# Kernel optimization log

Hardware: AMD Instinct MI355X
Metric: run time of the kernel (lower is better)

Reference implementation:

```python
"""Two-layer hybrid decoder trunk (interleaved token mixers, post-norm DeepNorm, adaLN conditioning).

Layer i uses token mixer (i mod 2): 0 -> forgetting attention (FoX), 1 -> sliding-window GQA with
learned attention sinks and partial rotary. Every token mixer is followed by a gated ConvFFN channel
mixer. Every sub-layer is x <- LayerNorm(alpha * x + (1 + gate) * F(x * (1 + scale) + shift)), where
(shift, scale, gate) come from the per-sequence conditioning vector c.

Inputs:  x (BATCH, SEQ, D_MODEL) f32, c (BATCH, D_MODEL) f32, positions (BATCH, SEQ) int32, weights.
Output:  (BATCH, SEQ, D_MODEL).
"""
import jax, jax.numpy as jnp
from jax import lax

D_MODEL = 2048
BATCH = 8
SEQ = 2048
DEPTH = 2

N_MIXERS = 2
N_FOX = (DEPTH + 1) // 2
N_SWA = DEPTH // 2
Q_BLOCK = 128

FOX_HEADS = 16
FOX_HEAD_DIM = D_MODEL // FOX_HEADS
FOX_WIDTH = FOX_HEADS * FOX_HEAD_DIM

SWA_HEAD_DIM = 64
SWA_Q_HEADS = D_MODEL // SWA_HEAD_DIM
SWA_KV_HEADS = SWA_Q_HEADS // 8
SWA_GROUP = SWA_Q_HEADS // SWA_KV_HEADS
SWA_WINDOW = 128
ROPE_THETA = 500000.0
ROPE_DIM = SWA_HEAD_DIM // 4

D_FF = 5632
CONV_WIDTH = 3

DEEPNORM_ALPHA = (2.0 * DEPTH) ** 0.25
DEEPNORM_BETA = (8.0 * DEPTH) ** -0.25
LN_EPS = 1e-5
ADA_SCALE = 0.2
MAX_POS_OFFSET = 4096


def layer_norm(x, g, b):
    xf = x.astype(jnp.float32)
    mu = jnp.mean(xf, axis=-1, keepdims=True)
    var = jnp.mean(jnp.square(xf - mu), axis=-1, keepdims=True)
    y = (xf - mu) * lax.rsqrt(var + LN_EPS)
    return (y * g.astype(jnp.float32) + b.astype(jnp.float32)).astype(x.dtype)


def rope_partial(t, pos):
    inv_freq = ROPE_THETA ** (-jnp.arange(0, ROPE_DIM, 2, dtype=jnp.float32) / ROPE_DIM)
    ang = pos.astype(jnp.float32)[..., None] * inv_freq
    cos = jnp.cos(ang)[:, :, None, :]
    sin = jnp.sin(ang)[:, :, None, :]
    tr = t[..., :ROPE_DIM].astype(jnp.float32)
    t1, t2 = tr[..., :ROPE_DIM // 2], tr[..., ROPE_DIM // 2:]
    rot = jnp.concatenate([t1 * cos - t2 * sin, t2 * cos + t1 * sin], axis=-1)
    return jnp.concatenate([rot.astype(t.dtype), t[..., ROPE_DIM:]], axis=-1)


def fox_attention(h, w_in, b_f, w_o):
    """Forgetting attention: softmax(q k^T / sqrt(d) + C_t - C_s) v, C = cumsum log sigmoid(forget logits)."""
    B, S, _ = h.shape
    H, dh = FOX_HEADS, FOX_HEAD_DIM
    proj = h @ w_in
    q = proj[..., :FOX_WIDTH].reshape(B, S, H, dh)
    k = proj[..., FOX_WIDTH:2 * FOX_WIDTH].reshape(B, S, H, dh)
    v = proj[..., 2 * FOX_WIDTH:3 * FOX_WIDTH].reshape(B, S, H, dh)
    f_logit = proj[..., 3 * FOX_WIDTH:] + b_f
    log_f = jax.nn.log_sigmoid(f_logit.astype(jnp.float32))
    cum = jnp.cumsum(log_f, axis=1).transpose(0, 2, 1)
    nb = S // Q_BLOCK
    q_blocks = q.reshape(B, nb, Q_BLOCK, H, dh).transpose(1, 0, 2, 3, 4)
    cq_blocks = cum.reshape(B, H, nb, Q_BLOCK).transpose(2, 0, 1, 3)
    key_pos = jnp.arange(S)
    scale = FOX_HEAD_DIM ** -0.5

    def one_block(args):
        qb, cqb, bi = args
        s = jnp.einsum('bqhd,bkhd->bhqk', qb, k).astype(jnp.float32) * scale
        s = s + cqb[..., None] - cum[:, :, None, :]
        q_pos = bi * Q_BLOCK + jnp.arange(Q_BLOCK)
        causal = key_pos[None, :] <= q_pos[:, None]
        s = jnp.where(causal, s, -jnp.inf)
        p = jax.nn.softmax(s, axis=-1).astype(v.dtype)
        return jnp.einsum('bhqk,bkhd->bqhd', p, v)

    o = lax.map(one_block, (q_blocks, cq_blocks, jnp.arange(nb)))
    o = o.transpose(1, 0, 2, 3, 4).reshape(B, S, FOX_WIDTH)
    return o @ w_o


def swa_attention(h, pos, w_in, sinks, w_o):
    """Causal sliding-window GQA (window 128) with per-head sink logits, banded 128-blocks."""
    B, S, _ = h.shape
    Hq, Hk, G, dh = SWA_Q_HEADS, SWA_KV_HEADS, SWA_GROUP, SWA_HEAD_DIM
    proj = h @ w_in
    q = proj[..., :Hq * dh].reshape(B, S, Hq, dh)
    k = proj[..., Hq * dh:(Hq + Hk) * dh].reshape(B, S, Hk, dh)
    v = proj[..., (Hq + Hk) * dh:].reshape(B, S, Hk, dh)
    q = rope_partial(q, pos)
    k = rope_partial(k, pos)
    nb = S // Q_BLOCK
    qb = q.reshape(B, nb, Q_BLOCK, Hk, G, dh)

    def band(t):
        tb = t.reshape(B, nb, Q_BLOCK, Hk, dh)
        prev = jnp.concatenate([jnp.zeros_like(tb[:, :1]), tb[:, :-1]], axis=1)
        return jnp.concatenate([prev, tb], axis=2)

    kb, vb = band(k), band(v)
    s = jnp.einsum('bnqhgd,bnkhd->bnhgqk', qb, kb).astype(jnp.float32) * (dh ** -0.5)
    qi = jnp.arange(Q_BLOCK)[:, None]
    kj = jnp.arange(2 * Q_BLOCK)[None, :]
    rel = qi + Q_BLOCK - kj
    key_abs = (jnp.arange(nb) * Q_BLOCK)[:, None] - Q_BLOCK + kj
    mask = (rel >= 0)[None] & (rel < SWA_WINDOW)[None] & (key_abs[:, None, :] >= 0)
    s = jnp.where(mask[None, :, None, None], s, -jnp.inf)
    sink = jnp.broadcast_to(sinks.astype(jnp.float32).reshape(1, 1, Hk, G, 1, 1), s.shape[:-1] + (1,))
    p = jax.nn.softmax(jnp.concatenate([s, sink], axis=-1), axis=-1)[..., :-1].astype(v.dtype)
    o = jnp.einsum('bnhgqk,bnkhd->bnqhgd', p, vb).reshape(B, S, Hq * dh)
    return o @ w_o


def conv_ffn(h, w_up, conv_w, conv_b, w_down):
    """Gated MLP with causal depthwise conv (width 3) between up-projection and SiLU gate."""
    S = h.shape[1]
    u = h @ w_up
    up = jnp.pad(u, ((0, 0), (CONV_WIDTH - 1, 0), (0, 0)))
    u = sum(up[:, j:j + S] * conv_w[j] for j in range(CONV_WIDTH)) + conv_b
    g, val = u[..., :D_FF], u[..., D_FF:]
    return (jax.nn.silu(g) * val) @ w_down


def setup_inputs(seed: int = 0) -> dict:
    key = jax.random.key(seed)
    ks = jax.random.split(key, 20)
    f32 = jnp.float32
    n = lambda k, shape, s: (jax.random.normal(k, shape, f32) * s)
    D = D_MODEL
    x = n(ks[0], (BATCH, SEQ, D), 1.0)
    c = n(ks[1], (BATCH, D), 1.0)
    offset = jax.random.randint(ks[2], (BATCH, 1), 0, MAX_POS_OFFSET, dtype=jnp.int32)
    positions = (offset + jnp.arange(SEQ, dtype=jnp.int32)[None, :]).astype(jnp.int32)
    fox_w_in = n(ks[3], (N_FOX, D, 3 * FOX_WIDTH + FOX_HEADS), D ** -0.5)
    fox_b_f = n(ks[4], (N_FOX, FOX_HEADS), 0.1)
    fox_w_o = n(ks[5], (N_FOX, FOX_WIDTH, D), FOX_WIDTH ** -0.5 * DEEPNORM_BETA)
    swa_w_in = n(ks[6], (N_SWA, D, (SWA_Q_HEADS + 2 * SWA_KV_HEADS) * SWA_HEAD_DIM), D ** -0.5)
    swa_sinks = n(ks[7], (N_SWA, SWA_Q_HEADS), 0.5)
    swa_w_o = n(ks[8], (N_SWA, SWA_Q_HEADS * SWA_HEAD_DIM, D), (SWA_Q_HEADS * SWA_HEAD_DIM) ** -0.5 * DEEPNORM_BETA)
    ada_w = n(ks[9], (DEPTH, D, 6 * D), ADA_SCALE * D ** -0.5)
    ada_b = n(ks[10], (DEPTH, 6 * D), 0.02)
    ffn_w_up = n(ks[11], (DEPTH, D, 2 * D_FF), D ** -0.5)
    ffn_conv_w = n(ks[12], (DEPTH, CONV_WIDTH, 2 * D_FF), CONV_WIDTH ** -0.5)
    ffn_conv_b = n(ks[13], (DEPTH, 2 * D_FF), 0.02)
    ffn_w_down = n(ks[14], (DEPTH, D_FF, D), D_FF ** -0.5 * DEEPNORM_BETA)
    ln_mix_g = 1.0 + n(ks[15], (DEPTH, D), 0.02)
    ln_mix_b = n(ks[16], (DEPTH, D), 0.02)
    ln_ffn_g = 1.0 + n(ks[17], (DEPTH, D), 0.02)
    ln_ffn_b = n(ks[18], (DEPTH, D), 0.02)
    return {"x": x, "c": c, "positions": positions,
            "fox_w_in": fox_w_in, "fox_b_f": fox_b_f, "fox_w_o": fox_w_o,
            "swa_w_in": swa_w_in, "swa_sinks": swa_sinks, "swa_w_o": swa_w_o,
            "ada_w": ada_w, "ada_b": ada_b,
            "ffn_w_up": ffn_w_up, "ffn_conv_w": ffn_conv_w, "ffn_conv_b": ffn_conv_b, "ffn_w_down": ffn_w_down,
            "ln_mix_g": ln_mix_g, "ln_mix_b": ln_mix_b, "ln_ffn_g": ln_ffn_g, "ln_ffn_b": ln_ffn_b}


def reference(x, c, positions, fox_w_in, fox_b_f, fox_w_o, swa_w_in, swa_sinks, swa_w_o,
              ada_w, ada_b, ffn_w_up, ffn_conv_w, ffn_conv_b, ffn_w_down,
              ln_mix_g, ln_mix_b, ln_ffn_g, ln_ffn_b):
    c_act = jax.nn.silu(c)
    for i in range(DEPTH):
        mod = c_act @ ada_w[i] + ada_b[i]
        sh1, sc1, g1, sh2, sc2, g2 = jnp.split(mod[:, None, :], 6, axis=-1)
        h = x * (1.0 + sc1) + sh1
        j = i // N_MIXERS
        if i % N_MIXERS == 0:
            y = fox_attention(h, fox_w_in[j], fox_b_f[j], fox_w_o[j])
        else:
            y = swa_attention(h, positions, swa_w_in[j], swa_sinks[j], swa_w_o[j])
        x = layer_norm(DEEPNORM_ALPHA * x + (1.0 + g1) * y, ln_mix_g[i], ln_mix_b[i])
        h = x * (1.0 + sc2) + sh2
        y = conv_ffn(h, ffn_w_up[i], ffn_conv_w[i], ffn_conv_b[i], ffn_w_down[i])
        x = layer_norm(DEEPNORM_ALPHA * x + (1.0 + g2) * y, ln_ffn_g[i], ln_ffn_b[i])
    return x
```

## Files before the change

### kernel.hip

```cpp
#include <hip/hip_runtime.h>
#include <hip/hip_cooperative_groups.h>
#include <cstdio>
#include <cstdint>
#include <cmath>
namespace cg = cooperative_groups;
__device__ __forceinline__ int opaque_tid() { int t = threadIdx.x; asm volatile("" : "+v"(t)); return t & 511; }
namespace pg8 {
#define PG8_LAS __attribute__((address_space(3)))
typedef unsigned short bf16_t;
typedef short bf16x8 __attribute__((ext_vector_type(8)));
typedef float f32x4 __attribute__((ext_vector_type(4)));
typedef unsigned u32x4 __attribute__((ext_vector_type(4)));
typedef unsigned u32x2 __attribute__((ext_vector_type(2)));
constexpr int BM = 256, BK = 64, HALF = 128, HTB = HALF * BK * 2  , STAGE_BYTES = 8 * HTB, NXCD = 8, WGM = 8;

__host__ __device__ __forceinline__ int lds_byte(int r, int c) { const int st = (r >> 4) * 2 + (c >> 5), rr = r & 15, cc = c & 31, ob = rr * 64 + cc * 2; return st * 1024 + (ob ^ (((ob >> 9) & 1) << 5)); }
__host__ __device__ __forceinline__ void stage_rc(int b, int& R, int& C) { const int st = b / 1024, sb = b % 1024, swz = sb ^ (((sb >> 9) & 1) << 5); R = (st >> 1) * 16 + swz / 64; C = (st & 1) * 32 + (swz % 64) / 2; }
__host__ __device__ __forceinline__ int perm32(int rho) { const int n = rho >> 4, i = rho & 15; return 8 * (i >> 2) + 4 * n + (i & 3); }

struct Unit { int pm, pn; };
struct Gemm { const bf16_t* A; const bf16_t* Bt; int M, N, K; };

struct StaticOrder {
    int nM, nN, nwg, G, c;
    __host__ __device__ void init(int M, int N, int G_, int c_) { nM = M / BM; nN = N / BM; nwg = nM * nN; G = G_; c = c_; }
    __host__ __device__ bool next(int i, Unit& u) const {
        const long L = (long)i * G + c; if (L >= nwg) return false;
        int wgid = (int)L; { const int q = nwg / NXCD, r = nwg % NXCD, xcd = wgid % NXCD, off = wgid / NXCD; wgid = (xcd < r ? xcd * (q + 1) : r * (q + 1) + (xcd - r) * q) + off; }
        const int nig = WGM * nN, gid = wgid / nig, fm = gid * WGM, gsz = (nM - fm) < WGM ? (nM - fm) : WGM;
        u.pm = fm + ((wgid % nig) % gsz); u.pn = (wgid % nig) / gsz; return true;
    }
    __device__ __forceinline__ void a_ready(const Unit&) const {}
    __device__ __forceinline__ void done(const Unit&) const {}
};

__device__ __forceinline__ unsigned cvt_pk_bf16(float lo, float hi) { unsigned r; asm volatile("v_cvt_pk_bf16_f32 %0, %1, %2" : "=v"(r) : "v"(lo), "v"(hi)); return r; }
struct EpiBf16 {
    static constexpr bool PERM = true, AFTER_DRAIN = false;
    bf16_t* O; int ldc; int split_cols; size_t split_stride;
    __device__ __forceinline__ void operator()(const f32x4 (&acc)[2][2][4][2], const Unit& u, int wr, int wc, int fr, int fq) const {
        const int row0 = u.pm * BM + wr * 64 + fr; int colt = u.pn * BM; bf16_t* base = O;
        if (split_cols) { const int t = colt / split_cols; base += (size_t)t * split_stride; colt -= t * split_cols; }
        const int col0 = colt + wc * 32 + 8 * fq;
#pragma unroll
        for (int ai = 0; ai < 2; ++ai)
#pragma unroll
            for (int m = 0; m < 4; ++m) { bf16_t* rowp = base + (size_t)(row0 + ai * HALF + m * 16) * ldc + col0;
#pragma unroll
                for (int bj = 0; bj < 2; ++bj) { const f32x4 v0 = acc[ai][bj][m][0], v1 = acc[ai][bj][m][1];
                    u32x4 w; w.x = cvt_pk_bf16(v0[0], v0[1]); w.y = cvt_pk_bf16(v0[2], v0[3]); w.z = cvt_pk_bf16(v1[0], v1[1]); w.w = cvt_pk_bf16(v1[2], v1[3]);
                    *(u32x4*)(rowp + bj * HALF) = w; } }
    }
};
struct EpiZ {
    static constexpr bool PERM = false, AFTER_DRAIN = false;
    const float* xres; float* z; const float* gate; float alpha;
    __device__ __forceinline__ void operator()(const f32x4 (&acc)[2][2][4][2], const Unit& u, int wr, int wc, int fr, int fq) const {
        const float* gv = gate + (size_t)(u.pm >> 3) * 12288;
        const int col0 = u.pn * BM + wc * 32 + 4 * fq;
        f32x4 g[2][2];
#pragma unroll
        for (int bj = 0; bj < 2; ++bj)
#pragma unroll
            for (int n = 0; n < 2; ++n) g[bj][n] = *(const f32x4*)(gv + col0 + bj * HALF + n * 16) + 1.0f;
#pragma unroll
        for (int ai = 0; ai < 2; ++ai)
#pragma unroll
            for (int m = 0; m < 4; ++m) { const size_t off = (size_t)(u.pm * BM + ai * HALF + wr * 64 + m * 16 + fr) * 2048 + col0;
#pragma unroll
                for (int bj = 0; bj < 2; ++bj)
#pragma unroll
                    for (int n = 0; n < 2; ++n) { const f32x4 xr = *(const f32x4*)(xres + off + bj * HALF + n * 16);
                        *(f32x4*)(z + off + bj * HALF + n * 16) = xr * alpha + g[bj][n] * acc[ai][bj][m][n]; }
                asm volatile("" ::: "memory"); }
    }
};
__device__ __forceinline__ float dpp_ror1(float v) { return __builtin_bit_cast(float, __builtin_amdgcn_update_dpp(0, __builtin_bit_cast(int, v), 0x121, 0xf, 0xf, false)); }
__device__ __forceinline__ float dpp_ror2(float v) { return __builtin_bit_cast(float, __builtin_amdgcn_update_dpp(0, __builtin_bit_cast(int, v), 0x122, 0xf, 0xf, false)); }
struct EpiUp {
    static constexpr bool PERM = true, AFTER_DRAIN = false;
    bf16_t* act; float* ubuf; const float* cw; const float* cb; PG8_LAS unsigned char* halo;
    __device__ __forceinline__ void operator()(const f32x4 (&acc)[2][2][4][2], const Unit& u, int wr, int wc, int fr, int fq) const {
        const int tcol = wc * 32 + 8 * fq;
        const int ch0 = u.pn * 128 + tcol;
        if (fr >= 14) {
#pragma unroll
            for (int ai = 0; ai < 2; ++ai) { const int blk = 2 * ai + wr;
                if (blk < 3) {
#pragma unroll
                    for (int bj = 0; bj < 2; ++bj)
#pragma unroll
                        for (int n = 0; n < 2; ++n) *(PG8_LAS f32x4*)(halo + (size_t)(((blk * 2 + (fr - 14)) * 256) + bj * 128 + tcol + 4 * n) * 4) = acc[ai][bj][3][n];
                } }
            if (wr == 1) {
#pragma unroll
                for (int bj = 0; bj < 2; ++bj)
#pragma unroll
                    for (int n = 0; n < 2; ++n) *(f32x4*)(ubuf + ((size_t)((u.pm * 4 + 2 + (fr - 14)) * 2 + bj)) * 5632 + ch0 + 4 * n) = acc[1][bj][3][n];
            }
        }
        if (wr == 0 && fr < 2) {
#pragma unroll
            for (int bj = 0; bj < 2; ++bj)
#pragma unroll
                for (int n = 0; n < 2; ++n) *(f32x4*)(ubuf + ((size_t)((u.pm * 4 + fr) * 2 + bj)) * 5632 + ch0 + 4 * n) = acc[0][bj][0][n];
// ... 449 lines not shown
        if (hi == 0) li_l[r32] = ps;
        asm volatile("s_waitcnt lgkmcnt(0)" ::: "memory");
        bf16* Ow = O + (size_t)(b * 2048 + 128 * n + 32 * c4) * OP + hq * 64;
#pragma unroll
        for (int r = 0; r < 16; ++r) { const int orow = fox::crow(r, hi); const float rl = __builtin_amdgcn_rcpf(li_l[orow]);
#pragma unroll
            for (int d0 = 0; d0 < 2; ++d0) { const float v = o[d0][r] * rl; const float vn = __shfl_xor(v, 1);
                if ((r32 & 1) == 0) *(unsigned*)(Ow + (size_t)orow * OP + d0 * 32 + r32) = fox::cvtpk(v, vn); } }
        asm volatile("s_waitcnt lgkmcnt(0)" ::: "memory");
    }
    __syncthreads();
}
}
#define LAS __attribute__((address_space(3)))
typedef unsigned short bf16_t;
typedef float f32x4 __attribute__((ext_vector_type(4)));
typedef unsigned u32x4 __attribute__((ext_vector_type(4)));
typedef unsigned u32x2 __attribute__((ext_vector_type(2)));
typedef short bf16x8 __attribute__((ext_vector_type(8)));
constexpr int M = 16384, DM = 2048, SEQ = 2048, NB = 8, DFF = 5632, NFIN = 6160, NSIN = 2560;
constexpr float LN_EPS = 1e-5f, ALPHA = 1.4142135623730951f;
constexpr size_t MiB = 1u << 20;
constexpr size_t WS_MOD = 1 * MiB;
constexpr size_t WS_ROPE = 2 * MiB;
constexpr size_t WS_LOGF = 3 * MiB;
constexpr size_t WS_UBUF = 4 * MiB;
constexpr size_t WS_WFIN = 16 * MiB;
constexpr size_t WS_WFO = 42 * MiB;
constexpr size_t WS_WSIN = 50 * MiB;
constexpr size_t WS_WSO = 60 * MiB;
constexpr size_t WS_WUP = 68 * MiB;
constexpr size_t WS_WDN = 156 * MiB;
constexpr size_t WS_H = 200 * MiB;
constexpr size_t WS_Z = 264 * MiB;
constexpr size_t WS_Q = 392 * MiB;
constexpr size_t WS_K = 456 * MiB, WS_V = 520 * MiB;
constexpr size_t WS_O = 584 * MiB;
constexpr size_t WS_END = 648 * MiB;
constexpr int LDS_HALO = 131072, LDS_PTAB = 139264, LDS_XB = 139264 + 512, LDS_BYTES = 147456;

__device__ __forceinline__ unsigned pk2(float lo, float hi) { return pg8::cvt_pk_bf16(lo, hi); }
__device__ __forceinline__ float wave_sum(float v) {
#pragma unroll
    for (int o = 1; o < 64; o <<= 1) v += __shfl_xor(v, o);
    return v;
}
__device__ __forceinline__ int perm_up(int n) { const int half = n >= DFF ? 1 : 0, ch = n - half * DFF; return (ch >> 7) * 256 + half * 128 + (ch & 127); }
template <int MODE> __device__ __forceinline__ void tr_item(const float* W, int K, int N, bf16_t* WT, LAS float* scr, int item, int lane) {
    const int nblk = (N + 31) / 32, kb = item / nblk, nb = item % nblk, k0 = 64 * kb, n0 = 32 * nb;
    const int nn = n0 + (lane & 31); const bool ok = nn < N;
#pragma unroll 8
    for (int i = 0; i < 32; ++i) { const int kk = 2 * i + (lane >> 5); scr[kk * 33 + (lane & 31)] = ok ? W[(size_t)(k0 + kk) * N + nn] : 0.f; }
    asm volatile("s_waitcnt lgkmcnt(0)" ::: "memory");
    const int c = lane & 7;
#pragma unroll
    for (int j = 0; j < 4; ++j) { const int n = (lane >> 3) + 8 * j; const LAS float* s = scr + (8 * c) * 33 + n;
        u32x4 o; o.x = pk2(s[0 * 33], s[1 * 33]); o.y = pk2(s[2 * 33], s[3 * 33]); o.z = pk2(s[4 * 33], s[5 * 33]); o.w = pk2(s[6 * 33], s[7 * 33]);
        const int ng = n0 + n; if (ng < N) { const int dr = MODE == 1 ? perm_up(ng) : ng; *(u32x4*)(WT + (size_t)dr * K + k0 + 8 * c) = o; } }
    asm volatile("s_waitcnt lgkmcnt(0)" ::: "memory");
}
__device__ __forceinline__ float log_sigmoid(float x) { return fminf(x, 0.f) - log1pf(expf(-fabsf(x))); }
// ... 46 lines not shown
        unsigned nloc = b.st[0], nx = b.st[1];
        if (nloc == 0u) { xcd_barrier_complete(bar, b.x, nloc, nx); b.st[0] = nloc; b.st[1] = nx; }
        const unsigned old = xb_add(&bar[XB_XSUB(b.x)], 1u);
        const unsigned gen = old / nloc;
        if (old + 1u == (gen + 1u) * nloc) {
            __builtin_amdgcn_fence(__ATOMIC_RELEASE, "agent");
            asm volatile("s_waitcnt vmcnt(0)" ::: "memory");
            const unsigned og = xb_add(&bar[XB_TOP], 1u);
            const unsigned tg = og / nx;
            if (og + 1u == (tg + 1u) * nx) xb_add(&bar[XB_TOPGEN], 1u);
            else XB_SPIN(xb_ld(&bar[XB_TOPGEN]) == tg, bar);
            __builtin_amdgcn_fence(__ATOMIC_ACQUIRE, "agent");
            xb_add(&bar[XB_XGEN(b.x)], 1u);
            asm volatile("s_waitcnt vmcnt(0)" ::: "memory");
        } else {
            XB_SPIN(xb_ld(&bar[XB_XGEN(b.x)]) == gen, bar);
            __builtin_amdgcn_fence(__ATOMIC_ACQUIRE, "agent");
            asm volatile("s_waitcnt vmcnt(0)" ::: "memory");
        }
    }
    __syncthreads();
}

#ifndef PH
#define PH 0xFFFF
#endif
#define ON(k) ((PH >> (k)) & 1)
struct Args { const void* in[19]; float* out; unsigned char* ws; };
__device__ __forceinline__ const void* ldp(LAS unsigned long long* ptab, int i) { const unsigned long long v = ptab[i];
    const unsigned lo = __builtin_amdgcn_readfirstlane((unsigned)v), hi = __builtin_amdgcn_readfirstlane((unsigned)(v >> 32)); return (const void*)(const __attribute__((address_space(1))) void*)(((unsigned long long)hi << 32) | lo); }

__global__ void __launch_bounds__(512, 2) fwd_kernel(Args a) {
    extern __shared__ __attribute__((aligned(16))) unsigned char lds[];
    cg::grid_group grid = cg::this_grid();
#define tid (opaque_tid())
#define lane (opaque_tid() & 63)
#define wid (__builtin_amdgcn_readfirstlane(opaque_tid() >> 6))
    constexpr int G = 256, NGW = G * 8;
#define bid ((int)blockIdx.x)
#define vcu ((bid % 8) * (G / 8) + bid / 8)
#define gw (bid * 8 + wid)
    LAS unsigned long long* ptab = (LAS unsigned long long*)(lds + LDS_PTAB);
    if (tid < 19) ptab[tid] = (unsigned long long)a.in[tid];
    if (tid == 19) ptab[19] = (unsigned long long)a.out;
    if (tid == 20) ptab[20] = (unsigned long long)a.ws;
    if (tid == 21) { ((LAS unsigned*)(lds + LDS_XB))[0] = 0u; ((LAS unsigned*)(lds + LDS_XB))[1] = 0u; }
    __syncthreads();
    (void)xcd_barrier_post((unsigned*)a.ws, (volatile LAS unsigned*)(lds + LDS_XB));
#define GBAR() do { XcdBarrier b_; b_.bar = (unsigned*)WSP; b_.x = xb_xcc_id(); b_.st = (volatile LAS unsigned*)(lds + LDS_XB); xcd_barrier(b_); } while (0)
#define LDP(i) ldp(ptab, (i))
#define x_in ((const float*)LDP(0))
#define c_in ((const float*)LDP(1))
#define pos_in ((const int*)LDP(2))
#define fox_w_in ((const float*)LDP(3))
#define fox_b_f ((const float*)LDP(4))
#define fox_w_o ((const float*)LDP(5))
#define swa_w_in ((const float*)LDP(6))
#define swa_sinks ((const float*)LDP(7))
#define swa_w_o ((const float*)LDP(8))
#define ada_w ((const float*)LDP(9))
#define ada_b ((const float*)LDP(10))
#define ffn_w_up ((const float*)LDP(11))
#define ffn_conv_w ((const float*)LDP(12))
#define ffn_conv_b ((const float*)LDP(13))
#define ffn_w_down ((const float*)LDP(14))
#define ln_mix_g ((const float*)LDP(15))
#define ln_mix_b ((const float*)LDP(16))
#define ln_ffn_g ((const float*)LDP(17))
#define ln_ffn_b ((const float*)LDP(18))
#define xcur ((float*)LDP(19))
#define WSP ((unsigned char*)LDP(20))
#define mod ((float*)(WSP + WS_MOD))
#define rope ((float*)(WSP + WS_ROPE))
#define logf_ ((float*)(WSP + WS_LOGF))
#define ubuf ((float*)(WSP + WS_UBUF))
#define Wfin ((bf16_t*)(WSP + WS_WFIN))
#define Wfo ((bf16_t*)(WSP + WS_WFO))
#define Wsin ((bf16_t*)(WSP + WS_WSIN))
#define Wso ((bf16_t*)(WSP + WS_WSO))
#define Wup ((bf16_t*)(WSP + WS_WUP))
#define Wdn ((bf16_t*)(WSP + WS_WDN))
#define Hb ((bf16_t*)(WSP + WS_H))
#define Zb ((float*)(WSP + WS_Z))
#define Qb ((bf16_t*)(WSP + WS_Q))
#define Kb ((bf16_t*)(WSP + WS_K))
#define Vb ((bf16_t*)(WSP + WS_V))
#define Ob ((bf16_t*)(WSP + WS_O))
#define Actb Qb

    if (ON(0)) {
        const int i = bid * 512 + tid;
        float* rope_ = rope; const int* pos_ = pos_in;
        if (i < M * 8) { const int m = i >> 3, f = i & 7; const float inv = (float)pow(500000.0, -(double)f / 8.0); const float ang = (float)pos_[m] * inv;
            rope_[m * 16 + f] = (float)cos((double)ang); rope_[m * 16 + 8 + f] = (float)sin((double)ang); }
    }
    if (ON(1) && bid < 192) {
        LAS float* sc = (LAS float*)lds; LAS float* red = (LAS float*)(lds + 65536);
        const float* cin_ = c_in; const float* adaw_ = ada_w; const float* adab_ = ada_b; float* mod_ = mod;
        for (int i = tid; i < NB * DM; i += 512) { const int b = i >> 11, k = i & 2047; const float v = cin_[i]; sc[k * 8 + b] = v / (1.f + expf(-v)); }
        __syncthreads();
        const int l = bid / 96, n0 = (bid % 96) * 128, kq = tid >> 5, cl = tid & 31;
        const float* W = adaw_ + (size_t)l * DM * 12288 + n0 + 4 * cl;
        f32x4 acc[8];
#pragma unroll
        for (int b = 0; b < 8; ++b) acc[b] = (f32x4){0.f, 0.f, 0.f, 0.f};
#pragma unroll 4
        for (int kk = 0; kk < 128; ++kk) { const int k = kq + 16 * kk; const f32x4 w = *(const f32x4*)(W + (size_t)k * 12288);
            const f32x4 s0 = *(const LAS f32x4*)(sc + k * 8), s1 = *(const LAS f32x4*)(sc + k * 8 + 4);
            acc[0] += w * s0[0]; acc[1] += w * s0[1]; acc[2] += w * s0[2]; acc[3] += w * s0[3]; acc[4] += w * s1[0]; acc[5] += w * s1[1]; acc[6] += w * s1[2]; acc[7] += w * s1[3]; }
#pragma unroll
        for (int b = 0; b < 8; ++b) *(LAS f32x4*)(red + (kq * 8 + b) * 128 + 4 * cl) = acc[b];
        __syncthreads();
        for (int o = tid; o < 1024; o += 512) { const int b = o >> 7, col = o & 127; float s = 0.f;
#pragma unroll
            for (int q = 0; q < 16; ++q) s += red[(q * 8 + b) * 128 + col];
            mod_[(size_t)(l * 8 + b) * 12288 + n0 + col] = s + adab_[l * 12288 + n0 + col]; }
        __syncthreads();
    }
    if (ON(2)) {
        LAS float* scr = (LAS float*)(lds + wid * 16384);
        const float* p_fin = fox_w_in; const float* p_fo = fox_w_o; const float* p_sin = swa_w_in; const float* p_so = swa_w_o; const float* p_up = ffn_w_up; const float* p_dn = ffn_w_down; unsigned char* wsl = WSP;
        constexpr int I_FIN = 32 * 193, I_SQ = 32 * 64, I_SIN = 32 * 80, I_UP = 32 * 352, I_DN = 88 * 64;
        constexpr int NITEMS = I_FIN + 2 * I_SQ + I_SIN + 2 * I_UP + 2 * I_DN;
        for (int it = gw; it < NITEMS; it += NGW) {
            int r = it;
            if (r < I_FIN) { tr_item<0>(p_fin, DM, NFIN, (bf16_t*)(wsl + WS_WFIN), scr, r, lane); continue; } r -= I_FIN;
            if (r < I_SQ) { tr_item<0>(p_fo, DM, DM, (bf16_t*)(wsl + WS_WFO), scr, r, lane); continue; } r -= I_SQ;
            if (r < I_SIN) { tr_item<0>(p_sin, DM, NSIN, (bf16_t*)(wsl + WS_WSIN), scr, r, lane); continue; } r -= I_SIN;
            if (r < I_SQ) { tr_item<0>(p_so, DM, DM, (bf16_t*)(wsl + WS_WSO), scr, r, lane); continue; } r -= I_SQ;
            if (r < 2 * I_UP) { const int l = r / I_UP; tr_item<1>(p_up + (size_t)l * DM * 2 * DFF, DM, 2 * DFF, (bf16_t*)(wsl + WS_WUP) + (size_t)l * 2 * DFF * DM, scr, r - l * I_UP, lane); continue; } r -= 2 * I_UP;
            { const int l = r / I_DN; tr_item<0>(p_dn + (size_t)l * DFF * DM, DFF, DM, (bf16_t*)(wsl + WS_WDN) + (size_t)l * DM * DFF, scr, r - l * I_DN, lane); }
        }
    }
    grid.sync();

    for (int l = 0; l < 2; ++l) {
#define modl (mod + (size_t)l * 8 * 12288)
        if (ON(3) && l == 0) {
            const float* xin_ = x_in; const float* mod0_ = modl; bf16_t* hb_ = Hb;
            for (int m = gw; m < M; m += NGW) { const float* sh = mod0_ + (size_t)(m >> 11) * 12288; const float* scv = sh + 2048;
                const f32x4* xr = (const f32x4*)(xin_ + (size_t)m * DM) + lane; u32x2* ho = (u32x2*)(hb_ + (size_t)m * DM) + lane;
#pragma unroll
                for (int j = 0; j < 8; ++j) { const f32x4 v = xr[64 * j], s = *((const f32x4*)scv + lane + 64 * j), t = *((const f32x4*)sh + lane + 64 * j);
                    const f32x4 h = v * (s + 1.0f) + t; u32x2 w; w.x = pk2(h[0], h[1]); w.y = pk2(h[2], h[3]); ho[64 * j] = w; } }
            GBAR();
        }
        if (l == 0) {
            if (ON(4) && wid < 4) { const int m0 = (bid * 4 + wid) * 16; const bf16_t* hb_ = Hb; const bf16_t* wf_ = Wfin; const float* bfp_ = fox_b_f; float* lfo_ = logf_;
                if (m0 < M) { const bf16_t* ap = hb_ + (size_t)(m0 + (lane & 15)) * DM + 8 * (lane >> 4); const bf16_t* bp = wf_ + (size_t)(6144 + (lane & 15)) * DM + 8 * (lane >> 4);
                    f32x4 c0 = {0.f, 0.f, 0.f, 0.f}, c1 = c0, c2 = c0, c3 = c0;
#pragma unroll 2
                    for (int kk = 0; kk < 64; kk += 4) {
                        c0 = __builtin_amdgcn_mfma_f32_16x16x32_bf16(*(const bf16x8*)(ap + kk * 32), *(const bf16x8*)(bp + kk * 32), c0, 0, 0, 0);
                        c1 = __builtin_amdgcn_mfma_f32_16x16x32_bf16(*(const bf16x8*)(ap + kk * 32 + 32), *(const bf16x8*)(bp + kk * 32 + 32), c1, 0, 0, 0);
                        c2 = __builtin_amdgcn_mfma_f32_16x16x32_bf16(*(const bf16x8*)(ap + kk * 32 + 64), *(const bf16x8*)(bp + kk * 32 + 64), c2, 0, 0, 0);
                        c3 = __builtin_amdgcn_mfma_f32_16x16x32_bf16(*(const bf16x8*)(ap + kk * 32 + 96), *(const bf16x8*)(bp + kk * 32 + 96), c3, 0, 0, 0); }
                    const f32x4 cs = (c0 + c1) + (c2 + c3); const float bf = bfp_[lane & 15];
#pragma unroll
                    for (int r = 0; r < 4; ++r) lfo_[(size_t)(m0 + (lane >> 4) * 4 + r) * 16 + (lane & 15)] = log_sigmoid(cs[r] + bf); } }
            if (ON(5)) { pg8::Gemm g{Hb, Wfin, M, 6144, DM}; pg8::StaticOrder S; S.init(M, 6144, G, bid);
              pg8::EpiBf16 E{Qb, DM, DM, (size_t)(WS_K - WS_Q) / 2};
              pg8::gemm_phase<pg8::EpiBf16, pg8::StaticOrder, true, true>((LAS unsigned char*)lds, g, S, E); }
            GBAR();
            if (ON(6)) {
                fox::Seam S;
                auto mk = [](int j, int vcu_, const bf16_t* Q, const bf16_t* K, const bf16_t* V, bf16_t* O, const float* lf) {
                    const int item = vcu_ + 256 * (j >> 1), bh = item >> 2, xq = item & 3, qb = (j & 1) ? 7 - xq : xq, b = bh >> 4, h = bh & 15;
                    fox::BlockRef r; const size_t ro = (size_t)(b * SEQ) * DM + h * 128;
                    r.Q = Q + ro + (size_t)(qb * 256) * DM; r.K = K + ro; r.V = V + ro; r.O = O + ro + (size_t)(qb * 256) * DM; r.lf = lf + (size_t)(b * SEQ) * 16 + h; r.P0 = qb * 256; return r; };
                { const float* lfp_ = logf_;
                  for (int j = 0; j < 4; ++j) { const fox::BlockRef r = mk(j, vcu, nullptr, nullptr, nullptr, nullptr, lfp_); fox::key_bias(r, (char*)lds, j); } }
                int vc2 = vcu; asm volatile("" : "+s"(vc2));
                const bf16_t* q_ = Qb; const bf16_t* k_ = Kb; const bf16_t* v_ = Vb; bf16_t* o_ = Ob;
                fox::BlockRef cur = mk(0, vc2, q_, k_, v_, o_, nullptr);
                fox::prime(cur, (char*)lds, S);
                for (int j = 0; j < 4; ++j) { const fox::BlockRef nxt = (j < 3) ? mk(j + 1, vc2, q_, k_, v_, o_, nullptr) : cur;
                    fox::block(cur, nxt, (char*)lds, S, j); cur = nxt; }
            }
            GBAR();
        } else {
            if (ON(7)) { pg8::Gemm g{Hb, Wsin, M, NSIN, DM}; pg8::StaticOrder S; S.init(M, NSIN, G, bid);
              pg8::EpiBf16 E{Qb, NSIN, 0, 0};
              pg8::gemm_phase<pg8::EpiBf16, pg8::StaticOrder, true, true>((LAS unsigned char*)lds, g, S, E); }
            GBAR();
            if (ON(8)) { const bf16_t* qkv_ = Qb; bf16_t* o_ = Ob; const float* rp_ = rope; const float* sk_ = swa_sinks;
              for (int u = vcu; u < 512; u += G) { const int hk = u & 3, n = (u >> 2) & 15, b = u >> 6; swa::unit(b, n, hk, qkv_, o_, rp_, sk_, (char*)lds); } }
            GBAR();
        }
        if (ON(9)) { pg8::Gemm g{Ob, l == 0 ? Wfo : Wso, M, DM, DM}; pg8::StaticOrder S; S.init(M, DM, G, bid);
          pg8::EpiZ E{l == 0 ? x_in : xcur, Zb, modl + 2 * 2048, ALPHA};
          pg8::gemm_phase<pg8::EpiZ, pg8::StaticOrder, true, true>((LAS unsigned char*)lds, g, S, E); }
        GBAR();
#define LN_PHASE(GV, BV, SHV, SCV, WRITE_H) do { const float* zb_ = Zb; float* xc_ = xcur; bf16_t* hb_ = Hb; const float* gv_ = (GV); const float* bv_ = (BV); const float* shv_ = (SHV); const float* scv_ = (SCV); \
        for (int m = gw; m < M; m += NGW) { const f32x4* zr = (const f32x4*)(zb_ + (size_t)m * DM) + lane; f32x4 v[8]; float s = 0.f; \
            _Pragma("unroll") for (int j = 0; j < 8; ++j) { v[j] = zr[64 * j]; s += (v[j][0] + v[j][1]) + (v[j][2] + v[j][3]); } \
            const float mean = wave_sum(s) * (1.f / DM); float s2 = 0.f; \
            _Pragma("unroll") for (int j = 0; j < 8; ++j) { v[j] = v[j] - mean; s2 += (v[j][0] * v[j][0] + v[j][1] * v[j][1]) + (v[j][2] * v[j][2] + v[j][3] * v[j][3]); } \
            const float rstd = 1.f / sqrtf(wave_sum(s2) * (1.f / DM) + LN_EPS); \
            f32x4* xo = (f32x4*)(xc_ + (size_t)m * DM) + lane; u32x2* ho = (u32x2*)(hb_ + (size_t)m * DM) + lane; \
            const float* shp = shv_ + (size_t)(m >> 11) * 12288; const float* scp = scv_ + (size_t)(m >> 11) * 12288; \
            _Pragma("unroll") for (int j = 0; j < 8; ++j) { const f32x4 gg = *((const f32x4*)gv_ + lane + 64 * j), bb = *((const f32x4*)bv_ + lane + 64 * j); \
                const f32x4 y = v[j] * rstd * gg + bb; xo[64 * j] = y; \
                if (WRITE_H) { const f32x4 sv = *((const f32x4*)scp + lane + 64 * j), tv = *((const f32x4*)shp + lane + 64 * j); const f32x4 h = y * (sv + 1.0f) + tv; \
                    u32x2 w; w.x = pk2(h[0], h[1]); w.y = pk2(h[2], h[3]); ho[64 * j] = w; } } } } while (0)
        if (ON(10)) LN_PHASE(ln_mix_g + l * DM, ln_mix_b + l * DM, modl + 3 * 2048, modl + 4 * 2048, true);
        GBAR();
        if (ON(11)) { pg8::Gemm g{Hb, Wup + (size_t)l * 2 * DFF * DM, M, 2 * DFF, DM}; pg8::StaticOrder S; S.init(M, 2 * DFF, G, bid);
          pg8::EpiUp E{Actb, ubuf, ffn_conv_w + (size_t)l * 3 * 2 * DFF, ffn_conv_b + (size_t)l * 2 * DFF, (LAS unsigned char*)lds + LDS_HALO};
          pg8::gemm_phase<pg8::EpiUp, pg8::StaticOrder, true, true>((LAS unsigned char*)lds, g, S, E); }
        GBAR();
        if (ON(12)) {
            const float* cw = ffn_conv_w + (size_t)l * 3 * 2 * DFF; const float* cb = ffn_conv_b + (size_t)l * 2 * DFF; const float* ub_ = ubuf; bf16_t* act_ = Actb;
            for (int i = bid * 512 + tid; i < 64 * 2 * (DFF / 4); i += G * 512) { const int pm = i / (2 * (DFF / 4)), rem = i % (2 * (DFF / 4)), r = rem / (DFF / 4), c4 = (rem % (DFF / 4)) * 4;
                if ((pm & 7) == 0) continue;
                f32x4 y[2];
#pragma unroll
                for (int hf = 0; hf < 2; ++hf) { const float* up = ub_ + ((size_t)((pm - 1) * 4) * 2 + hf) * DFF + c4; const float* uc = ub_ + ((size_t)(pm * 4) * 2 + hf) * DFF + c4;
                    const f32x4 um2 = *(const f32x4*)(up + (size_t)2 * 2 * DFF), um1 = *(const f32x4*)(up + (size_t)3 * 2 * DFF), u0 = *(const f32x4*)(uc), u1 = *(const f32x4*)(uc + (size_t)2 * DFF);
                    const int ci = hf * DFF + c4; const f32x4 w0 = *(const f32x4*)(cw + ci), w1 = *(const f32x4*)(cw + 2 * DFF + ci), w2 = *(const f32x4*)(cw + 4 * DFF + ci), b4 = *(const f32x4*)(cb + ci);
                    y[hf] = (r == 0) ? (w0 * um2 + w1 * um1 + w2 * u0 + b4) : (w0 * um1 + w1 * u0 + w2 * u1 + b4); }
                float o[4];
#pragma unroll
                for (int e = 0; e < 4; ++e) { const float gq = y[0][e]; o[e] = gq / (1.f + expf(-gq)) * y[1][e]; }
                u32x2 w; w.x = pk2(o[0], o[1]); w.y = pk2(o[2], o[3]); *(u32x2*)(act_ + (size_t)(pm * 256 + r) * DFF + c4) = w; }
        }
        GBAR();
        if (ON(13)) { pg8::Gemm g{Actb, Wdn + (size_t)l * DM * DFF, M, DM, DFF}; pg8::StaticOrder S; S.init(M, DM, G, bid);
          pg8::EpiZ E{xcur, Zb, modl + 5 * 2048, ALPHA};
          pg8::gemm_phase<pg8::EpiZ, pg8::StaticOrder, true, true>((LAS unsigned char*)lds, g, S, E); }
        GBAR();
        if (!ON(14)) {} else if (l == 0) { LN_PHASE(ln_ffn_g, ln_ffn_b, mod + (size_t)8 * 12288, mod + (size_t)8 * 12288 + 2048, true); GBAR(); }
        else { LN_PHASE(ln_ffn_g + DM, ln_ffn_b + DM, mod, mod, false); }
    }
}

extern "C" void kernel_launch(void* const* d_in, const int* in_sizes, int n_in, void* d_out, int out_size, void* d_ws, size_t ws_size, hipStream_t stream) {
    static int grid = 0;
    if (grid == 0) {
        if (n_in != 19 || out_size != M * DM || ws_size < WS_END) { fprintf(stderr, "kernel_launch: unexpected shapes (n_in %d out %d ws %zu)\n", n_in, out_size, ws_size); grid = -1; return; }
        int dev = 0, cus = 0, per_cu = 0;
        (void)hipGetDevice(&dev); (void)hipDeviceGetAttribute(&cus, hipDeviceAttributeMultiprocessorCount, dev);
        if (hipFuncSetAttribute((const void*)fwd_kernel, hipFuncAttributeMaxDynamicSharedMemorySize, LDS_BYTES) != hipSuccess) { fprintf(stderr, "kernel_launch: hipFuncSetAttribute failed\n"); grid = -1; return; }
        if (hipOccupancyMaxActiveBlocksPerMultiprocessor(&per_cu, (const void*)fwd_kernel, 512, LDS_BYTES) != hipSuccess || per_cu < 1) { fprintf(stderr, "kernel_launch: occupancy query says %d\n", per_cu); per_cu = 1; }
        (void)hipGetLastError();
        if (cus != 256) fprintf(stderr, "kernel_launch: %d CUs (built for 256)\n", cus);
        grid = 256;
    }
    if (grid < 0) return;
    if (hipMemsetAsync(d_ws, 0, 16384, stream) != hipSuccess) { fprintf(stderr, "kernel_launch: memset failed\n"); return; }
    Args a{};
    for (int i = 0; i < 19; ++i) a.in[i] = d_in[i];
    a.out = (float*)d_out; a.ws = (unsigned char*)d_ws;
    void* params[] = {&a};
    const hipError_t e = hipLaunchCooperativeKernel((const void*)fwd_kernel, dim3(grid), dim3(512), params, LDS_BYTES, stream);
    if (e != hipSuccess) fprintf(stderr, "kernel_launch: cooperative launch failed: %s\n", hipGetErrorString(e));
// ... 2 lines not shown
```

Measured before the change: 3.895 ms.

## Defer LayerNorm application into next residual GEMM epilogue using saved row stats

LayerNorm phases now save per-row mean and rstd and skip writing the normalized f32 residual, except in the final layer. The following residual GEMM epilogue rebuilds alpha*LN(z) from z, the stats and the gamma/beta vectors, and overwrites z in place. This removes a full f32 activation write per intermediate LayerNorm. LN and the first modulation phase also handle two rows per wave, and epilogues fetch pointers from the LDS pointer table instead of carrying them in the struct. The cost is extra per-element arithmetic and stats loads inside the GEMM epilogues.

```diff
diff --git a/kernel.hip b/kernel.hip
--- a/kernel.hip
+++ b/kernel.hip
@@ -4,6 +4,10 @@
 #include <cstdint>
 #include <cmath>
 namespace cg = cooperative_groups;
+typedef __attribute__((address_space(3))) unsigned long long* ptab_t;
+__device__ __forceinline__ const void* ldp(ptab_t ptab, int i) { const unsigned long long v = ptab[i];
+    const unsigned lo = __builtin_amdgcn_readfirstlane((unsigned)v), hi = __builtin_amdgcn_readfirstlane((unsigned)(v >> 32)); return (const void*)(const __attribute__((address_space(1))) void*)(((unsigned long long)hi << 32) | lo); }
+constexpr size_t WSO_MOD = (size_t)1 << 20, WSO_STATS = ((size_t)1 << 20) + 786432, WSO_Z = (size_t)264 << 20, WSO_UBUF = (size_t)4 << 20, WSO_Q = (size_t)392 << 20;
 __device__ __forceinline__ int opaque_tid() { int t = threadIdx.x; asm volatile("" : "+v"(t)); return t & 511; }
 namespace pg8 {
 #define PG8_LAS __attribute__((address_space(3)))
@@ -37,8 +41,9 @@
 __device__ __forceinline__ unsigned cvt_pk_bf16(float lo, float hi) { unsigned r; asm volatile("v_cvt_pk_bf16_f32 %0, %1, %2" : "=v"(r) : "v"(lo), "v"(hi)); return r; }
 struct EpiBf16 {
     static constexpr bool PERM = true, AFTER_DRAIN = false;
-    bf16_t* O; int ldc; int split_cols; size_t split_stride;
+    ptab_t ptab; int ldc; int split_cols; size_t split_stride;
     __device__ __forceinline__ void operator()(const f32x4 (&acc)[2][2][4][2], const Unit& u, int wr, int wc, int fr, int fq) const {
+        bf16_t* O = (bf16_t*)((unsigned char*)ldp(ptab, 20) + WSO_Q);
         const int row0 = u.pm * BM + wr * 64 + fr; int colt = u.pn * BM; bf16_t* base = O;
         if (split_cols) { const int t = colt / split_cols; base += (size_t)t * split_stride; colt -= t * split_cols; }
         const int col0 = colt + wc * 32 + 8 * fq;
@@ -54,8 +59,13 @@
 };
 struct EpiZ {
     static constexpr bool PERM = false, AFTER_DRAIN = false;
-    const float* xres; float* z; const float* gate; float alpha;
+    ptab_t ptab; int l, sub;
     __device__ __forceinline__ void operator()(const f32x4 (&acc)[2][2][4][2], const Unit& u, int wr, int wc, int fr, int fq) const {
+        constexpr float alpha = 1.4142135623730951f;
+        unsigned char* wsp = (unsigned char*)ldp(ptab, 20);
+        float* z = (float*)(wsp + WSO_Z); const float* gate = (const float*)(wsp + WSO_MOD) + (size_t)l * 8 * 12288 + (sub ? 5 : 2) * 2048;
+        const float* xres = (const float*)ldp(ptab, 0); const float* stats = (sub == 0 && l == 0) ? nullptr : (const float*)(wsp + WSO_STATS);
+        const float* lg = sub ? (const float*)ldp(ptab, 15) + l * 2048 : (const float*)ldp(ptab, 17); const float* lb = sub ? (const float*)ldp(ptab, 16) + l * 2048 : (const float*)ldp(ptab, 18);
         const float* gv = gate + (size_t)(u.pm >> 3) * 12288;
         const int col0 = u.pn * BM + wc * 32 + 4 * fq;
         f32x4 g[2][2];
@@ -63,24 +73,46 @@
         for (int bj = 0; bj < 2; ++bj)
 #pragma unroll
             for (int n = 0; n < 2; ++n) g[bj][n] = *(const f32x4*)(gv + col0 + bj * HALF + n * 16) + 1.0f;
-#pragma unroll
-        for (int ai = 0; ai < 2; ++ai)
-#pragma unroll
-            for (int m = 0; m < 4; ++m) { const size_t off = (size_t)(u.pm * BM + ai * HALF + wr * 64 + m * 16 + fr) * 2048 + col0;
-#pragma unroll
-                for (int bj = 0; bj < 2; ++bj)
-#pragma unroll
-                    for (int n = 0; n < 2; ++n) { const f32x4 xr = *(const f32x4*)(xres + off + bj * HALF + n * 16);
-                        *(f32x4*)(z + off + bj * HALF + n * 16) = xr * alpha + g[bj][n] * acc[ai][bj][m][n]; }
-                asm volatile("" ::: "memory"); }
+        if (stats == nullptr) {
+#pragma unroll
+            for (int ai = 0; ai < 2; ++ai)
+#pragma unroll
+                for (int m = 0; m < 4; ++m) { const size_t off = (size_t)(u.pm * BM + ai * HALF + wr * 64 + m * 16 + fr) * 2048 + col0;
+#pragma unroll
+                    for (int bj = 0; bj < 2; ++bj)
+#pragma unroll
+                        for (int n = 0; n < 2; ++n) { const f32x4 xr = *(const f32x4*)(xres + off + bj * HALF + n * 16);
+                            *(f32x4*)(z + off + bj * HALF + n * 16) = xr * alpha + g[bj][n] * acc[ai][bj][m][n]; }
+                    asm volatile("" ::: "memory"); }
+        } else {
+            f32x4 wg[2][2], wb[2][2];
+#pragma unroll
+            for (int bj = 0; bj < 2; ++bj)
+#pragma unroll
+                for (int n = 0; n < 2; ++n) { wg[bj][n] = *(const f32x4*)(lg + col0 + bj * HALF + n * 16) * alpha; wb[bj][n] = *(const f32x4*)(lb + col0 + bj * HALF + n * 16) * alpha; }
+#pragma unroll
+            for (int ai = 0; ai < 2; ++ai)
+#pragma unroll
+                for (int m = 0; m < 4; ++m) { const int row = u.pm * BM + ai * HALF + wr * 64 + m * 16 + fr; const size_t off = (size_t)row * 2048 + col0;
+                    const float mean = stats[2 * row], rstd = stats[2 * row + 1];
+#pragma unroll
+                    for (int bj = 0; bj < 2; ++bj)
+#pragma unroll
+                        for (int n = 0; n < 2; ++n) { const f32x4 zo = *(const f32x4*)(z + off + bj * HALF + n * 16);
+                            *(f32x4*)(z + off + bj * HALF + n * 16) = ((zo - mean) * rstd) * wg[bj][n] + wb[bj][n] + g[bj][n] * acc[ai][bj][m][n]; }
+                    asm volatile("" ::: "memory"); }
+        }
     }
 };
 __device__ __forceinline__ float dpp_ror1(float v) { return __builtin_bit_cast(float, __builtin_amdgcn_update_dpp(0, __builtin_bit_cast(int, v), 0x121, 0xf, 0xf, false)); }
 __device__ __forceinline__ float dpp_ror2(float v) { return __builtin_bit_cast(float, __builtin_amdgcn_update_dpp(0, __builtin_bit_cast(int, v), 0x122, 0xf, 0xf, false)); }
 struct EpiUp {
     static constexpr bool PERM = true, AFTER_DRAIN = false;
-    bf16_t* act; float* ubuf; const float* cw; const float* cb; PG8_LAS unsigned char* halo;
+    ptab_t ptab; int l; PG8_LAS unsigned char* halo;
     __device__ __forceinline__ void operator()(const f32x4 (&acc)[2][2][4][2], const Unit& u, int wr, int wc, int fr, int fq) const {
+        unsigned char* wsp = (unsigned char*)ldp(ptab, 20);
+        bf16_t* act = (bf16_t*)(wsp + WSO_Q); float* ubuf = (float*)(wsp + WSO_UBUF);
+        const float* cw = (const float*)ldp(ptab, 12) + (size_t)l * 3 * 11264; const float* cb = (const float*)ldp(ptab, 13) + (size_t)l * 11264;
         const int tcol = wc * 32 + 8 * fq;
         const int ch0 = u.pn * 128 + tcol;
         if (fr >= 14) {
@@ -576,6 +608,7 @@
 constexpr float LN_EPS = 1e-5f, ALPHA = 1.4142135623730951f;
 constexpr size_t MiB = 1u << 20;
 constexpr size_t WS_MOD = 1 * MiB;
+constexpr size_t WS_STATS = 1 * MiB + 786432;
 constexpr size_t WS_ROPE = 2 * MiB;
 constexpr size_t WS_LOGF = 3 * MiB;
 constexpr size_t WS_UBUF = 4 * MiB;
@@ -591,6 +624,7 @@
 constexpr size_t WS_K = 456 * MiB, WS_V = 520 * MiB;
 constexpr size_t WS_O = 584 * MiB;
 constexpr size_t WS_END = 648 * MiB;
+static_assert(WSO_MOD == WS_MOD && WSO_STATS == WS_STATS && WSO_Z == WS_Z && WSO_UBUF == WS_UBUF && WSO_Q == WS_Q, "ws map");
 constexpr int LDS_HALO = 131072, LDS_PTAB = 139264, LDS_XB = 139264 + 512, LDS_BYTES = 147456;
 
 __device__ __forceinline__ unsigned pk2(float lo, float hi) { return pg8::cvt_pk_bf16(lo, hi); }
@@ -683,13 +717,16 @@
     __syncthreads();
 }
 
+#ifndef DUPMASK
+#define DUPMASK 0
+#endif
+#define DUP(k) for (int rep_ = 0; rep_ < 1 + ((DUPMASK >> (k)) & 1); ++rep_)
 #ifndef PH
 #define PH 0xFFFF
 #endif
 #define ON(k) ((PH >> (k)) & 1)
 struct Args { const void* in[19]; float* out; unsigned char* ws; };
-__device__ __forceinline__ const void* ldp(LAS unsigned long long* ptab, int i) { const unsigned long long v = ptab[i];
-    const unsigned lo = __builtin_amdgcn_readfirstlane((unsigned)v), hi = __builtin_amdgcn_readfirstlane((unsigned)(v >> 32)); return (const void*)(const __attribute__((address_space(1))) void*)(((unsigned long long)hi << 32) | lo); }
+
 
 __global__ void __launch_bounds__(512, 2) fwd_kernel(Args a) {
     extern __shared__ __attribute__((aligned(16))) unsigned char lds[];
@@ -701,13 +738,14 @@
 #define bid ((int)blockIdx.x)
 #define vcu ((bid % 8) * (G / 8) + bid / 8)
 #define gw (bid * 8 + wid)
-    LAS unsigned long long* ptab = (LAS unsigned long long*)(lds + LDS_PTAB);
+    ptab_t ptab = (ptab_t)(lds + LDS_PTAB);
     if (tid < 19) ptab[tid] = (unsigned long long)a.in[tid];
     if (tid == 19) ptab[19] = (unsigned long long)a.out;
     if (tid == 20) ptab[20] = (unsigned long long)a.ws;
     if (tid == 21) { ((LAS unsigned*)(lds + LDS_XB))[0] = 0u; ((LAS unsigned*)(lds + LDS_XB))[1] = 0u; }
     __syncthreads();
     (void)xcd_barrier_post((unsigned*)a.ws, (volatile LAS unsigned*)(lds + LDS_XB));
+    if (a.out == nullptr) grid.sync();
 #define GBAR() do { XcdBarrier b_; b_.bar = (unsigned*)WSP; b_.x = xb_xcc_id(); b_.st = (volatile LAS unsigned*)(lds + LDS_XB); xcd_barrier(b_); } while (0)
 #define LDP(i) ldp(ptab, (i))
 #define x_in ((const float*)LDP(0))
@@ -733,6 +771,7 @@
 #define WSP ((unsigned char*)LDP(20))
 #define mod ((float*)(WSP + WS_MOD))
 #define rope ((float*)(WSP + WS_ROPE))
+#define stats_ ((float*)(WSP + WS_STATS))
 #define logf_ ((float*)(WSP + WS_LOGF))
 #define ubuf ((float*)(WSP + WS_UBUF))
 #define Wfin ((bf16_t*)(WSP + WS_WFIN))
@@ -749,6 +788,8 @@
 #define Ob ((bf16_t*)(WSP + WS_O))
 #define Actb Qb
 
+    DUP(0) {
+    __syncthreads();
     if (ON(0)) {
         const int i = bid * 512 + tid;
         float* rope_ = rope; const int* pos_ = pos_in;
@@ -793,17 +834,23 @@
             { const int l = r / I_DN; tr_item<0>(p_dn + (size_t)l * DFF * DM, DFF, DM, (bf16_t*)(wsl + WS_WDN) + (size_t)l * DM * DFF, scr, r - l * I_DN, lane); }
         }
     }
-    grid.sync();
+    }
+    GBAR();
 
     for (int l = 0; l < 2; ++l) {
 #define modl (mod + (size_t)l * 8 * 12288)
         if (ON(3) && l == 0) {
-            const float* xin_ = x_in; const float* mod0_ = modl; bf16_t* hb_ = Hb;
-            for (int m = gw; m < M; m += NGW) { const float* sh = mod0_ + (size_t)(m >> 11) * 12288; const float* scv = sh + 2048;
-                const f32x4* xr = (const f32x4*)(xin_ + (size_t)m * DM) + lane; u32x2* ho = (u32x2*)(hb_ + (size_t)m * DM) + lane;
-#pragma unroll
-                for (int j = 0; j < 8; ++j) { const f32x4 v = xr[64 * j], s = *((const f32x4*)scv + lane + 64 * j), t = *((const f32x4*)sh + lane + 64 * j);
-                    const f32x4 h = v * (s + 1.0f) + t; u32x2 w; w.x = pk2(h[0], h[1]); w.y = pk2(h[2], h[3]); ho[64 * j] = w; } }
+            const float* xin_ = x_in; const float* mod0_ = modl; bf16_t* hb_ = Hb; const int ln_ = lane;
+            for (int m = gw * 2; m < M; m += NGW * 2) { const float* sh = mod0_ + (size_t)(m >> 11) * 12288; const float* scv = sh + 2048;
+                const f32x4* xr = (const f32x4*)(xin_ + (size_t)m * DM) + ln_; u32x2* ho = (u32x2*)(hb_ + (size_t)m * DM) + ln_; f32x4 v[2][8];
+#pragma unroll
+                for (int q = 0; q < 2; ++q)
+#pragma unroll
+                    for (int j = 0; j < 8; ++j) v[q][j] = xr[q * (DM / 4) + 64 * j];
+#pragma unroll
+                for (int j = 0; j < 8; ++j) { const f32x4 sv = *((const f32x4*)scv + ln_ + 64 * j) + 1.0f, tv = *((const f32x4*)sh + ln_ + 64 * j);
+#pragma unroll
+                    for (int q = 0; q < 2; ++q) { const f32x4 h = v[q][j] * sv + tv; u32x2 w; w.x = pk2(h[0], h[1]); w.y = pk2(h[2], h[3]); ho[q * (DM / 4) + 64 * j] = w; } } }
             GBAR();
         }
         if (l == 0) {
@@ -819,11 +866,11 @@
                     const f32x4 cs = (c0 + c1) + (c2 + c3); const float bf = bfp_[lane & 15];
 #pragma unroll
                     for (int r = 0; r < 4; ++r) lfo_[(size_t)(m0 + (lane >> 4) * 4 + r) * 16 + (lane & 15)] = log_sigmoid(cs[r] + bf); } }
-            if (ON(5)) { pg8::Gemm g{Hb, Wfin, M, 6144, DM}; pg8::StaticOrder S; S.init(M, 6144, G, bid);
-              pg8::EpiBf16 E{Qb, DM, DM, (size_t)(WS_K - WS_Q) / 2};
+            DUP(8) if (ON(5)) { pg8::Gemm g{Hb, Wfin, M, 6144, DM}; pg8::StaticOrder S; S.init(M, 6144, G, bid);
+              pg8::EpiBf16 E{ptab, DM, DM, (size_t)(WS_K - WS_Q) / 2};
               pg8::gemm_phase<pg8::EpiBf16, pg8::StaticOrder, true, true>((LAS unsigned char*)lds, g, S, E); }
             GBAR();
-            if (ON(6)) {
+            DUP(2) if (ON(6)) {
                 fox::Seam S;
                 auto mk = [](int j, int vcu_, const bf16_t* Q, const bf16_t* K, const bf16_t* V, bf16_t* O, const float* lf) {
                     const int item = vcu_ + 256 * (j >> 1), bh = item >> 2, xq = item & 3, qb = (j & 1) ? 7 - xq : xq, b = bh >> 4, h = bh & 15;
@@ -841,33 +888,37 @@
             GBAR();
         } else {
             if (ON(7)) { pg8::Gemm g{Hb, Wsin, M, NSIN, DM}; pg8::StaticOrder S; S.init(M, NSIN, G, bid);
-              pg8::EpiBf16 E{Qb, NSIN, 0, 0};
+              pg8::EpiBf16 E{ptab, NSIN, 0, 0};
               pg8::gemm_phase<pg8::EpiBf16, pg8::StaticOrder, true, true>((LAS unsigned char*)lds, g, S, E); }
             GBAR();
-            if (ON(8)) { const bf16_t* qkv_ = Qb; bf16_t* o_ = Ob; const float* rp_ = rope; const float* sk_ = swa_sinks;
+            DUP(4) if (ON(8)) { const bf16_t* qkv_ = Qb; bf16_t* o_ = Ob; const float* rp_ = rope; const float* sk_ = swa_sinks;
               for (int u = vcu; u < 512; u += G) { const int hk = u & 3, n = (u >> 2) & 15, b = u >> 6; swa::unit(b, n, hk, qkv_, o_, rp_, sk_, (char*)lds); } }
             GBAR();
         }
-        if (ON(9)) { pg8::Gemm g{Ob, l == 0 ? Wfo : Wso, M, DM, DM}; pg8::StaticOrder S; S.init(M, DM, G, bid);
-          pg8::EpiZ E{l == 0 ? x_in : xcur, Zb, modl + 2 * 2048, ALPHA};
+        DUP(6) if (ON(9)) { pg8::Gemm g{Ob, l == 0 ? Wfo : Wso, M, DM, DM}; pg8::StaticOrder S; S.init(M, DM, G, bid);
+          pg8::EpiZ E{ptab, l, 0};
           pg8::gemm_phase<pg8::EpiZ, pg8::StaticOrder, true, true>((LAS unsigned char*)lds, g, S, E); }
         GBAR();
-#define LN_PHASE(GV, BV, SHV, SCV, WRITE_H) do { const float* zb_ = Zb; float* xc_ = xcur; bf16_t* hb_ = Hb; const float* gv_ = (GV); const float* bv_ = (BV); const float* shv_ = (SHV); const float* scv_ = (SCV); \
-        for (int m = gw; m < M; m += NGW) { const f32x4* zr = (const f32x4*)(zb_ + (size_t)m * DM) + lane; f32x4 v[8]; float s = 0.f; \
-            _Pragma("unroll") for (int j = 0; j < 8; ++j) { v[j] = zr[64 * j]; s += (v[j][0] + v[j][1]) + (v[j][2] + v[j][3]); } \
-            const float mean = wave_sum(s) * (1.f / DM); float s2 = 0.f; \
-            _Pragma("unroll") for (int j = 0; j < 8; ++j) { v[j] = v[j] - mean; s2 += (v[j][0] * v[j][0] + v[j][1] * v[j][1]) + (v[j][2] * v[j][2] + v[j][3] * v[j][3]); } \
-            const float rstd = 1.f / sqrtf(wave_sum(s2) * (1.f / DM) + LN_EPS); \
-            f32x4* xo = (f32x4*)(xc_ + (size_t)m * DM) + lane; u32x2* ho = (u32x2*)(hb_ + (size_t)m * DM) + lane; \
+#define LN_PHASE(GV, BV, SHV, SCV, WRITE_H, WRITE_X) do { const float* zb_ = Zb; float* xc_ = xcur; bf16_t* hb_ = Hb; float* st_ = stats_; const float* gv_ = (GV); const float* bv_ = (BV); const float* shv_ = (SHV); const float* scv_ = (SCV); \
+        const int ln_ = lane; \
+        for (int m = gw * 2; m < M; m += NGW * 2) { const f32x4* zr = (const f32x4*)(zb_ + (size_t)m * DM) + ln_; f32x4 v[2][8]; float s[2] = {0.f, 0.f}; \
+            _Pragma("unroll") for (int q = 0; q < 2; ++q) _Pragma("unroll") for (int j = 0; j < 8; ++j) v[q][j] = zr[q * (DM / 4) + 64 * j]; \
+            _Pragma("unroll") for (int q = 0; q < 2; ++q) _Pragma("unroll") for (int j = 0; j < 8; ++j) s[q] += (v[q][j][0] + v[q][j][1]) + (v[q][j][2] + v[q][j][3]); \
+            float mean[2], rstd[2]; \
+            _Pragma("unroll") for (int q = 0; q < 2; ++q) { mean[q] = wave_sum(s[q]) * (1.f / DM); float s2 = 0.f; \
+                _Pragma("unroll") for (int j = 0; j < 8; ++j) { v[q][j] = v[q][j] - mean[q]; s2 += (v[q][j][0] * v[q][j][0] + v[q][j][1] * v[q][j][1]) + (v[q][j][2] * v[q][j][2] + v[q][j][3] * v[q][j][3]); } \
+                rstd[q] = 1.f / sqrtf(wave_sum(s2) * (1.f / DM) + LN_EPS); } \
+            if (ln_ < 2) { st_[2 * (m + ln_)] = ln_ ? mean[1] : mean[0]; st_[2 * (m + ln_) + 1] = ln_ ? rstd[1] : rstd[0]; } \
             const float* shp = shv_ + (size_t)(m >> 11) * 12288; const float* scp = scv_ + (size_t)(m >> 11) * 12288; \
-            _Pragma("unroll") for (int j = 0; j < 8; ++j) { const f32x4 gg = *((const f32x4*)gv_ + lane + 64 * j), bb = *((const f32x4*)bv_ + lane + 64 * j); \
-                const f32x4 y = v[j] * rstd * gg + bb; xo[64 * j] = y; \
-                if (WRITE_H) { const f32x4 sv = *((const f32x4*)scp + lane + 64 * j), tv = *((const f32x4*)shp + lane + 64 * j); const f32x4 h = y * (sv + 1.0f) + tv; \
-                    u32x2 w; w.x = pk2(h[0], h[1]); w.y = pk2(h[2], h[3]); ho[64 * j] = w; } } } } while (0)
-        if (ON(10)) LN_PHASE(ln_mix_g + l * DM, ln_mix_b + l * DM, modl + 3 * 2048, modl + 4 * 2048, true);
+            _Pragma("unroll") for (int j = 0; j < 8; ++j) { const f32x4 gg = *((const f32x4*)gv_ + ln_ + 64 * j), bb = *((const f32x4*)bv_ + ln_ + 64 * j); \
+                f32x4 sv, tv; if (WRITE_H) { sv = *((const f32x4*)scp + ln_ + 64 * j) + 1.0f; tv = *((const f32x4*)shp + ln_ + 64 * j); } \
+                _Pragma("unroll") for (int q = 0; q < 2; ++q) { const f32x4 y = v[q][j] * rstd[q] * gg + bb; \
+                    if (WRITE_X) ((f32x4*)(xc_ + (size_t)(m + q) * DM) + ln_)[64 * j] = y; \
+                    if (WRITE_H) { const f32x4 h = y * sv + tv; u32x2 w; w.x = pk2(h[0], h[1]); w.y = pk2(h[2], h[3]); ((u32x2*)(hb_ + (size_t)(m + q) * DM) + ln_)[64 * j] = w; } } } } } while (0)
+        DUP(1) if (ON(10)) LN_PHASE(ln_mix_g + l * DM, ln_mix_b + l * DM, modl + 3 * 2048, modl + 4 * 2048, true, false);
         GBAR();
-        if (ON(11)) { pg8::Gemm g{Hb, Wup + (size_t)l * 2 * DFF * DM, M, 2 * DFF, DM}; pg8::StaticOrder S; S.init(M, 2 * DFF, G, bid);
-          pg8::EpiUp E{Actb, ubuf, ffn_conv_w + (size_t)l * 3 * 2 * DFF, ffn_conv_b + (size_t)l * 2 * DFF, (LAS unsigned char*)lds + LDS_HALO};
+        DUP(3) if (ON(11)) { pg8::Gemm g{Hb, Wup + (size_t)l * 2 * DFF * DM, M, 2 * DFF, DM}; pg8::StaticOrder S; S.init(M, 2 * DFF, G, bid);
+          pg8::EpiUp E{ptab, l, (LAS unsigned char*)lds + LDS_HALO};
           pg8::gemm_phase<pg8::EpiUp, pg8::StaticOrder, true, true>((LAS unsigned char*)lds, g, S, E); }
         GBAR();
         if (ON(12)) {
@@ -886,12 +937,12 @@
                 u32x2 w; w.x = pk2(o[0], o[1]); w.y = pk2(o[2], o[3]); *(u32x2*)(act_ + (size_t)(pm * 256 + r) * DFF + c4) = w; }
         }
         GBAR();
-        if (ON(13)) { pg8::Gemm g{Actb, Wdn + (size_t)l * DM * DFF, M, DM, DFF}; pg8::StaticOrder S; S.init(M, DM, G, bid);
-          pg8::EpiZ E{xcur, Zb, modl + 5 * 2048, ALPHA};
+        DUP(7) if (ON(13)) { pg8::Gemm g{Actb, Wdn + (size_t)l * DM * DFF, M, DM, DFF}; pg8::StaticOrder S; S.init(M, DM, G, bid);
+          pg8::EpiZ E{ptab, l, 1};
           pg8::gemm_phase<pg8::EpiZ, pg8::StaticOrder, true, true>((LAS unsigned char*)lds, g, S, E); }
         GBAR();
-        if (!ON(14)) {} else if (l == 0) { LN_PHASE(ln_ffn_g, ln_ffn_b, mod + (size_t)8 * 12288, mod + (size_t)8 * 12288 + 2048, true); GBAR(); }
-        else { LN_PHASE(ln_ffn_g + DM, ln_ffn_b + DM, mod, mod, false); }
+        DUP(1) if (!ON(14)) {} else if (l == 0) { LN_PHASE(ln_ffn_g, ln_ffn_b, mod + (size_t)8 * 12288, mod + (size_t)8 * 12288 + 2048, true, false); GBAR(); }
+        else { LN_PHASE(ln_ffn_g + DM, ln_ffn_b + DM, mod, mod, false, true); }
     }
 }
 
```

New measurement: 3.657 ms. 1.06x faster.
